# Optimization experiments

Measured on AMD Instinct MI355X. Metric: run time of the kernel, lower is better.

Reference implementation:

```python
"""Hybrid bidirectional encoder trunk: DEPTH layers of a Griffin-style gated parallel-branch token mixer.

Each layer runs, in order:
  1. a macaron half-step SwiGLU FFN;
  2. three parallel bidirectional token mixers on one RMSNorm-ed input:
     differential attention, multi-head latent attention, and windowed GQA with a sink logit;
  3. a 4-head cross-attention into the memory tokens;
  4. a second half-step SwiGLU FFN.
A final RMSNorm is applied after the last layer.

Inputs:
  x (BATCH, SEQ, D_MODEL) float32
  mem (BATCH, 256, D_MODEL) float32
  positions (BATCH, SEQ) int32
  per-layer weights stacked on a leading DEPTH axis.
Output: (BATCH, SEQ, D_MODEL).
"""
import math
import jax, jax.numpy as jnp
from jax import lax
import numpy as np

D_MODEL = 2048
BATCH = 1
SEQ = 8192
DEPTH = 4

BLOCK = 128
DIFF_HEADS = 8
DIFF_QK_DIM = 64
DIFF_V_DIM = 2 * DIFF_QK_DIM
MLA_HEADS = 8
MLA_Q_RANK = 512
MLA_KV_RANK = 512
MLA_NOPE = 128
MLA_ROPE = 64
MLA_V = 128
GQA_HEADS = 8
GQA_KV_HEADS = 2
GQA_GROUP = GQA_HEADS // GQA_KV_HEADS
GQA_DIM = 128
WINDOW = 128
N_BRANCH = 3
BRANCH_WIDTH = 1024
MEM_LEN = 256
XA_HEADS = 4
XA_DIM = 128
D_FF = 5632
ROPE_THETA = 10000.0
EPS = 1e-6
DIFF_SUBLN_EPS = 1e-5
NEG_INF = -1e30

DIFF_Q_COLS = DIFF_HEADS * 2 * DIFF_QK_DIM
DIFF_K_COLS = DIFF_HEADS * 2 * DIFF_QK_DIM
DIFF_V_COLS = DIFF_HEADS * DIFF_V_DIM
GQA_Q_COLS = GQA_HEADS * GQA_DIM
GQA_KV_COLS = GQA_KV_HEADS * GQA_DIM
IN_WIDTHS = (DIFF_Q_COLS, DIFF_K_COLS, DIFF_V_COLS, MLA_Q_RANK, MLA_KV_RANK, MLA_ROPE,
             GQA_Q_COLS, GQA_KV_COLS, GQA_KV_COLS)
D_IN = sum(IN_WIDTHS)
IN_SPLITS = tuple(int(v) for v in np.cumsum(IN_WIDTHS)[:-1])


def rms_norm(x, g, eps=EPS):
    xf = x.astype(jnp.float32)
    y = xf * lax.rsqrt(jnp.mean(xf * xf, axis=-1, keepdims=True) + eps)
    return (y * g.astype(jnp.float32)).astype(x.dtype)


def rope_tables(positions, dim):
    inv = ROPE_THETA ** (-jnp.arange(0, dim, 2, dtype=jnp.float32) / dim)
    ang = positions.astype(jnp.float32)[..., None] * inv
    return jnp.cos(ang), jnp.sin(ang)


def apply_rope(x, cos, sin):
    shape = cos.shape[:2] + (1,) * (x.ndim - 3) + cos.shape[-1:]
    c = cos.reshape(shape).astype(x.dtype)
    s = sin.reshape(shape).astype(x.dtype)
    x1, x2 = jnp.split(x, 2, axis=-1)
    return jnp.concatenate([x1 * c - x2 * s, x2 * c + x1 * s], axis=-1)


def to_query_blocks(t):
    b, s = t.shape[:2]
    t = t.reshape((b, s // BLOCK, BLOCK) + t.shape[2:])
    return jnp.moveaxis(t, 1, 0)


def from_query_blocks(t):
    t = jnp.moveaxis(t, 0, 1)
    return t.reshape((t.shape[0], t.shape[1] * t.shape[2]) + t.shape[3:])


def swiglu(x, w_gu, w_down):
    g, u = jnp.split(x @ w_gu, 2, axis=-1)
    return (jax.nn.silu(g) * u) @ w_down


def diff_attention(q, k, v, lam, sub_g, lambda_init):
    scale = DIFF_QK_DIM ** -0.5

    def block(qb):
        s = jnp.einsum('bqhcd,bkhcd->bhcqk', qb, k).astype(jnp.float32) * scale
        p = jax.nn.softmax(s, axis=-1)
        w = p[:, :, 0] - lam * p[:, :, 1]
        return jnp.einsum('bhqk,bkhd->bqhd', w.astype(v.dtype), v)

    o = from_query_blocks(lax.map(block, to_query_blocks(q)))
    o = rms_norm(o, sub_g, eps=DIFF_SUBLN_EPS) * (1.0 - lambda_init)
    return o.reshape(o.shape[:2] + (DIFF_HEADS * DIFF_V_DIM,))


def mla_attention(c_q, c_kv, k_rope, g_q, g_kv, w_uq, w_ukv, cos, sin):
    b, s = c_q.shape[:2]
    q = (rms_norm(c_q, g_q) @ w_uq).reshape(b, s, MLA_HEADS, MLA_NOPE + MLA_ROPE)
    q_nope = q[..., :MLA_NOPE]
    q_rope = apply_rope(q[..., MLA_NOPE:], cos, sin)
    kv = (rms_norm(c_kv, g_kv) @ w_ukv).reshape(b, s, MLA_HEADS, MLA_NOPE + MLA_V)
    k_nope = kv[..., :MLA_NOPE]
    v = kv[..., MLA_NOPE:]
    k_r = apply_rope(k_rope, cos, sin)
    scale = (MLA_NOPE + MLA_ROPE) ** -0.5

    def block(qs):
        qn, qr = qs
        sc = (jnp.einsum('bqhd,bkhd->bhqk', qn, k_nope).astype(jnp.float32)
              + jnp.einsum('bqhr,bkr->bhqk', qr, k_r).astype(jnp.float32)) * scale
        p = jax.nn.softmax(sc, axis=-1)
        return jnp.einsum('bhqk,bkhd->bqhd', p.astype(v.dtype), v)

    o = from_query_blocks(lax.map(block, (to_query_blocks(q_nope), to_query_blocks(q_rope))))
    return o.reshape(b, s, MLA_HEADS * MLA_V)


def window_gqa(q, k, v, sink):
    b, s = q.shape[:2]
    nb = s // BLOCK
    qb = q.reshape(b, nb, BLOCK, GQA_KV_HEADS, GQA_GROUP, GQA_DIM)

    def band(t):
        tb = t.reshape(b, nb, BLOCK, GQA_KV_HEADS, GQA_DIM)
        tp = jnp.pad(tb, ((0, 0), (1, 1), (0, 0), (0, 0), (0, 0)))
        return jnp.concatenate([tp[:, :-2], tp[:, 1:-1], tp[:, 2:]], axis=2)

    kb, vb = band(k), band(v)
    sc = jnp.einsum('bnqhgd,bnkhd->bnhgqk', qb, kb).astype(jnp.float32) * (GQA_DIM ** -0.5)
    r = jnp.arange(BLOCK)[:, None]
    c = jnp.arange(3 * BLOCK)[None, :]
    rel = c - BLOCK - r
    kpos = jnp.arange(nb)[:, None, None] * BLOCK - BLOCK + c
    valid = (jnp.abs(rel) <= WINDOW)[None] & (kpos >= 0) & (kpos < s)
    sc = jnp.where(valid[None, :, None, None], sc, NEG_INF)
    sink_col = jnp.broadcast_to(
        sink.astype(jnp.float32).reshape(1, 1, GQA_KV_HEADS, GQA_GROUP, 1, 1), sc.shape[:-1] + (1,))
    p = jax.nn.softmax(jnp.concatenate([sc, sink_col], axis=-1), axis=-1)[..., :-1]
    o = jnp.einsum('bnhgqk,bnkhd->bnqhgd', p.astype(v.dtype), vb)
    return o.reshape(b, s, GQA_HEADS * GQA_DIM)


def memory_cross_attention(hn, memn, wq, wkv, wo):
    b, s = hn.shape[:2]
    m = memn.shape[1]
    q = (hn @ wq).reshape(b, s, XA_HEADS, XA_DIM)
    kv = (memn @ wkv).reshape(b, m, 2, XA_HEADS, XA_DIM)
    sc = jnp.einsum('bqhd,bkhd->bhqk', q, kv[:, :, 0]).astype(jnp.float32) * (XA_DIM ** -0.5)
    p = jax.nn.softmax(sc, axis=-1)
    o = jnp.einsum('bhqk,bkhd->bqhd', p.astype(hn.dtype), kv[:, :, 1])
    return o.reshape(b, s, XA_HEADS * XA_DIM) @ wo


def setup_inputs(seed: int = 0) -> dict:
    key = jax.random.key(seed)
    ks = jax.random.split(key, 32)
    f32 = jnp.float32

    def w(k, shape, fan_in):
        return jax.random.normal(k, shape, f32) * (fan_in ** -0.5)

    def gain(k, shape):
        return 1.0 + 0.02 * jax.random.normal(k, shape, f32)

    L, D = DEPTH, D_MODEL
    return {
        'x': jax.random.normal(ks[0], (BATCH, SEQ, D), f32),
        'mem': jax.random.normal(ks[1], (BATCH, MEM_LEN, D), f32),
        'positions': jnp.broadcast_to(jnp.arange(SEQ, dtype=jnp.int32), (BATCH, SEQ)),
        'ffn1_norm': gain(ks[2], (L, D)),
        'ffn1_w_gu': w(ks[3], (L, D, 2 * D_FF), D),
        'ffn1_w_down': w(ks[4], (L, D_FF, D), D_FF),
        'mix_norm': gain(ks[5], (L, D)),
        'w_in': w(ks[6], (L, D, D_IN), D),
        'diff_lambda': 0.1 * jax.random.normal(ks[7], (L, 4, DIFF_QK_DIM), f32),
        'diff_subln': gain(ks[8], (L, DIFF_V_DIM)),
        'mla_q_norm': gain(ks[9], (L, MLA_Q_RANK)),
        'mla_kv_norm': gain(ks[10], (L, MLA_KV_RANK)),
        'mla_w_uq': w(ks[11], (L, MLA_Q_RANK, MLA_HEADS * (MLA_NOPE + MLA_ROPE)), MLA_Q_RANK),
        'mla_w_ukv': w(ks[12], (L, MLA_KV_RANK, MLA_HEADS * (MLA_NOPE + MLA_V)), MLA_KV_RANK),
        'gqa_sink': 0.5 * jax.random.normal(ks[13], (L, GQA_HEADS), f32),
        'w_branch': w(ks[14], (L, N_BRANCH, BRANCH_WIDTH, D), BRANCH_WIDTH),
        'w_gate': w(ks[15], (L, D, N_BRANCH * D), D),
        'b_gate': 0.02 * jax.random.normal(ks[16], (L, N_BRANCH * D), f32),
        'w_o': w(ks[17], (L, D, D), D),
        'xa_norm': gain(ks[18], (L, D)),
        'mem_norm': gain(ks[19], (L, D)),
        'xa_wq': w(ks[20], (L, D, XA_HEADS * XA_DIM), D),
        'xa_wkv': w(ks[21], (L, D, 2 * XA_HEADS * XA_DIM), D),
        'xa_wo': w(ks[22], (L, XA_HEADS * XA_DIM, D), XA_HEADS * XA_DIM),
        'ffn2_norm': gain(ks[23], (L, D)),
        'ffn2_w_gu': w(ks[24], (L, D, 2 * D_FF), D),
        'ffn2_w_down': w(ks[25], (L, D_FF, D), D_FF),
        'final_norm': gain(ks[26], (D,)),
    }


def reference(x, mem, positions, ffn1_norm, ffn1_w_gu, ffn1_w_down, mix_norm, w_in,
              diff_lambda, diff_subln, mla_q_norm, mla_kv_norm, mla_w_uq, mla_w_ukv,
              gqa_sink, w_branch, w_gate, b_gate, w_o, xa_norm, mem_norm, xa_wq, xa_wkv,
              xa_wo, ffn2_norm, ffn2_w_gu, ffn2_w_down, final_norm):
    b, s, d = x.shape
    cos64, sin64 = rope_tables(positions, DIFF_QK_DIM)
    cos128, sin128 = rope_tables(positions, GQA_DIM)
    h = x
    for l in range(DEPTH):
        lambda_init = 0.8 - 0.6 * math.exp(-0.3 * l)
        h = h + 0.5 * swiglu(rms_norm(h, ffn1_norm[l]), ffn1_w_gu[l], ffn1_w_down[l])

        u = rms_norm(h, mix_norm[l])
        dq, dk, dv, cq, ckv, kr, gq, gk, gv = jnp.split(u @ w_in[l], IN_SPLITS, axis=-1)

        dq = apply_rope(dq.reshape(b, s, DIFF_HEADS, 2, DIFF_QK_DIM), cos64, sin64)
        dk = apply_rope(dk.reshape(b, s, DIFF_HEADS, 2, DIFF_QK_DIM), cos64, sin64)
        dv = dv.reshape(b, s, DIFF_HEADS, DIFF_V_DIM)
        lp = diff_lambda[l].astype(jnp.float32)
        lam = jnp.exp(jnp.sum(lp[0] * lp[1])) - jnp.exp(jnp.sum(lp[2] * lp[3])) + lambda_init
        o_diff = diff_attention(dq, dk, dv, lam, diff_subln[l], lambda_init)

        o_mla = mla_attention(cq, ckv, kr, mla_q_norm[l], mla_kv_norm[l],
                              mla_w_uq[l], mla_w_ukv[l], cos64, sin64)

        gq = apply_rope(gq.reshape(b, s, GQA_HEADS, GQA_DIM), cos128, sin128)
        gk = apply_rope(gk.reshape(b, s, GQA_KV_HEADS, GQA_DIM), cos128, sin128)
        gv = gv.reshape(b, s, GQA_KV_HEADS, GQA_DIM)
        o_gqa = window_gqa(gq, gk, gv, gqa_sink[l])

        branches = jnp.stack([o_diff, o_mla, o_gqa], axis=2)
        gate = jax.nn.sigmoid((u @ w_gate[l] + b_gate[l]).astype(jnp.float32))
        gate = gate.astype(u.dtype).reshape(b, s, N_BRANCH, d)
        merged = jnp.sum(jnp.einsum('bsne,ned->bsnd', branches, w_branch[l]) * gate, axis=2)
        h = h + merged @ w_o[l]

        h = h + memory_cross_attention(rms_norm(h, xa_norm[l]), rms_norm(mem, mem_norm[l]),
                                       xa_wq[l], xa_wkv[l], xa_wo[l])

        h = h + 0.5 * swiglu(rms_norm(h, ffn2_norm[l]), ffn2_w_gu[l], ffn2_w_down[l])
    return rms_norm(h, final_norm)
```

## Files before the change

### kernel.hip

```cpp
#include <hip/hip_runtime.h>
#include <cstdio>
#include <cmath>
#include <cstdint>
#ifndef MK_PER_PHASE
#define MK_PER_PHASE 0
#endif
#ifndef MK_ONLY
#define MK_ONLY -1
#endif
#ifndef MK_DUP
#define MK_DUP -1
#endif
namespace pg8 {
#define PG8_LAS __attribute__((address_space(3)))
typedef unsigned short bf16_t;
typedef short bf16x8 __attribute__((ext_vector_type(8)));
typedef float f32x4 __attribute__((ext_vector_type(4)));
typedef unsigned u32x4 __attribute__((ext_vector_type(4)));
constexpr int BM = 256, BK = 64, HALF = 128, HTB = HALF * BK * 2, STAGE_BYTES = 8 * HTB, NXCD = 8, WGM = 8;

__host__ __device__ __forceinline__ int lds_byte(int r, int c) { const int st = (r >> 4) * 2 + (c >> 5), rr = r & 15, cc = c & 31, ob = rr * 64 + cc * 2; return st * 1024 + (ob ^ (((ob >> 9) & 1) << 5)); }
__host__ __device__ __forceinline__ void stage_rc(int b, int& R, int& C) { const int st = b / 1024, sb = b % 1024, swz = sb ^ (((sb >> 9) & 1) << 5); R = (st >> 1) * 16 + swz / 64; C = (st & 1) * 32 + (swz % 64) / 2; }
__host__ __device__ __forceinline__ int perm32(int rho) { const int n = rho >> 4, i = rho & 15; return 8 * (i >> 2) + 4 * n + (i & 3); }

// ... 256 lines not shown
                }
                if (pn >= 12 && pn < 16) { ss += __shfl_xor(ss, 16); ss += __shfl_xor(ss, 32);
                    if (fq == 0) rss_add(rssm + (pn >= 14 ? S : 0) + row, ss); } }
    }
};
struct EpiMlaUp {
    static constexpr bool PERM = true, CHAIN = false;
    bf16_t *QM, *KM, *VM; const float2* cs64; const rss_t* rssm;
    __device__ __forceinline__ void operator()(f32x4 (&acc)[2][2][4][2], const Unit& u, int wr, int wc, int fr, int fq) const {
        const int c8 = wc * 32 + 8 * fq;
        if (u.pm < 32) {
            const int row0 = u.pm * 256 + wr * 64 + fr;
#pragma unroll
            for (int bj = 0; bj < 2; ++bj) { const int col = u.pn * 256 + bj * 128 + c8, p = col % 192; const bool rp = p >= 128; const int a = rp ? ((p - 128) >> 3) : 0;
#pragma unroll
                for (int ai = 0; ai < 2; ++ai)
#pragma unroll
                    for (int m = 0; m < 4; ++m) { const int row = row0 + ai * 128 + m * 16; const float rs = rss_rstd(rssm + row, 1.f / 512.f); f32x4 v0 = acc[ai][bj][m][0] * rs, v1 = acc[ai][bj][m][1] * rs;
                        if (rp) rope8(v0, v1, cs64 + (size_t)row * 32 + a * 4);
                        *(u32x4*)(QM + (size_t)row * 1536 + col) = pack8(v0, v1); } }
        } else {
            const int row0 = (u.pm - 32) * 256 + wr * 64 + fr, h = u.pn - 6;
#pragma unroll
            for (int ai = 0; ai < 2; ++ai)
#pragma unroll
                for (int m = 0; m < 4; ++m) { const int row = row0 + ai * 128 + m * 16; const float rs = rss_rstd(rssm + S + row, 1.f / 512.f);
                    *(u32x4*)(KM + (size_t)row * 1536 + h * 192 + c8) = pack8(acc[ai][0][m][0] * rs, acc[ai][0][m][1] * rs);
                    *(u32x4*)(VM + (size_t)row * 1024 + h * 128 + c8) = pack8(acc[ai][1][m][0] * rs, acc[ai][1][m][1] * rs); }
        }
    }
};
struct EpiBranch {
    static constexpr bool PERM = true, CHAIN = true;
    const bf16_t* GATE; bf16_t* MG;
    __device__ __forceinline__ bool keep(const Unit& u) const { return (u.pm >> 5) < 2; }
    __device__ __forceinline__ void operator()(f32x4 (&acc)[2][2][4][2], const Unit& u, int wr, int wc, int fr, int fq) const {
        const int n = u.pm >> 5, row0 = (u.pm & 31) * 256 + wr * 64 + fr, col0 = (u.pn - 8 * n) * 256 + wc * 32 + 8 * fq;
#pragma unroll
        for (int ai = 0; ai < 2; ++ai)
#pragma unroll
            for (int m = 0; m < 4; ++m) { const int row = row0 + ai * 128 + m * 16;
#pragma unroll
                for (int bj = 0; bj < 2; ++bj) { const int col = col0 + bj * 128;
                    f32x4 g0, g1; unpack8(*(const u32x4*)(GATE + (size_t)row * 6144 + n * 2048 + col), g0, g1);
                    if (n < 2) { f32x4 h0, h1; unpack8(*(const u32x4*)(GATE + (size_t)row * 6144 + (n + 1) * 2048 + col), h0, h1);
#pragma unroll
                        for (int j = 0; j < 4; ++j) { acc[ai][bj][m][0][j] *= g0[j] * __builtin_amdgcn_rcpf(h0[j]); acc[ai][bj][m][1][j] *= g1[j] * __builtin_amdgcn_rcpf(h1[j]); }
                    } else *(u32x4*)(MG + (size_t)row * D + col) = pack8(acc[ai][bj][m][0] * g0, acc[ai][bj][m][1] * g1);
                } }
    }
};

struct MlaOrder {
    int G, c;
    __device__ bool next(int i, Unit& u) const { const int L = i * G + c; if (L < 192) { u.pm = L & 31; u.pn = L >> 5; return true; } if (L < 448) { const int l2 = L - 192; u.pm = 32 + (l2 & 31); u.pn = 6 + (l2 >> 5); return true; } return false; }
    __device__ __forceinline__ void a_ready(const Unit&) const {}
    __device__ __forceinline__ void done(const Unit&) const {}
};
struct BranchOrder {
    pg8::StaticOrder so;
    __device__ bool next(int i, Unit& u) const { const int t = i / 3, n = i - 3 * t; if (!so.map(t * so.G + so.c, u)) return false; u.pm += 32 * n; u.pn += 8 * n; return true; }
    __device__ __forceinline__ void a_ready(const Unit&) const {}
    __device__ __forceinline__ void done(const Unit&) const {}
};
struct KvxOrder {
    int G, c;
    __device__ bool next(int i, Unit& u) const { const int L = i * G + c; if (L >= 16) return false; u.pm = L >> 2; u.pn = L; return true; }
    __device__ __forceinline__ void a_ready(const Unit&) const {}
    __device__ __forceinline__ void done(const Unit&) const {}
};
}
namespace at {
typedef unsigned short bf16;
using bf16x8 = __attribute__((ext_vector_type(8))) short;
using s16x4  = __attribute__((ext_vector_type(4))) short;
using f32x16 = __attribute__((ext_vector_type(16))) float;
using u32x4  = __attribute__((ext_vector_type(4))) unsigned;
constexpr int KVBLK = 64, SHM_V = KVBLK * 128 * 2;
constexpr float THR = 8.f;
#define AT_SBAR() __builtin_amdgcn_sched_barrier(0)
#ifndef AT_GRP
#define AT_GRP 0
#endif
__device__ __forceinline__ int crow(int r, int hi) { return (r & 3) + 8 * (r >> 2) + 4 * hi; }
__device__ __forceinline__ unsigned cvtpk(float lo, float hi) { unsigned r; asm volatile("v_cvt_pk_bf16_f32 %0, %1, %2" : "=v"(r) : "v"(lo), "v"(hi)); return r; }

template <bool WIN>
__device__ __forceinline__ void partialSM(f32x16& p0, f32x16& p1, float& m_reg, float& mn, float& alpha, float C, float thr_raw, int krel, int hi) {
  if (WIN) {
#pragma unroll
    for (int r = 0; r < 16; ++r) { const int d0 = krel + crow(r, hi), d1 = d0 + 32;
      if (d0 > 128 || d0 < -128) p0[r] = -1e30f; if (d1 > 128 || d1 < -128) p1[r] = -1e30f; }
  }
  float pmax = p0[0];
#pragma unroll
  for (int r = 1; r < 16; ++r) pmax = fmaxf(pmax, p0[r]);
#pragma unroll
  for (int r = 0; r < 16; ++r) pmax = fmaxf(pmax, p1[r]);
  { auto rr = __builtin_amdgcn_permlane32_swap(__float_as_uint(pmax), __float_as_uint(pmax), false, false);
    pmax = fmaxf(__uint_as_float(rr[0]), __uint_as_float(rr[1])); }
  if (__builtin_expect(__all(pmax - m_reg <= thr_raw), 1)) { mn = m_reg; alpha = 1.f; }
  else { mn = fmaxf(m_reg, pmax); alpha = __builtin_amdgcn_exp2f((m_reg - mn) * C); m_reg = mn; }
  const float mnC = -mn * C;
#pragma unroll
  for (int r = 0; r < 16; ++r) p0[r] = fmaf(p0[r], C, mnC);
#pragma unroll
  for (int r = 0; r < 16; ++r) p1[r] = fmaf(p1[r], C, mnC);
#pragma unroll
  for (int r = 0; r < 16; ++r) p0[r] = __builtin_amdgcn_exp2f(p0[r]);
}
__device__ __forceinline__ void finishSM(f32x16& p0, f32x16& p1, float alpha, float& l_reg, bf16x8& pa0, bf16x8& pa1, bf16x8& pa2, bf16x8& pa3) {
#pragma unroll
  for (int r = 0; r < 16; ++r) p1[r] = __builtin_amdgcn_exp2f(p1[r]);
  float ps = 0;
#pragma unroll
  for (int r = 0; r < 16; ++r) ps += p0[r];
#pragma unroll
  for (int r = 0; r < 16; ++r) ps += p1[r];
  { auto rr = __builtin_amdgcn_permlane32_swap(__float_as_uint(ps), __float_as_uint(ps), false, false);
    ps = __uint_as_float(rr[0]) + __uint_as_float(rr[1]); }
  l_reg = l_reg * alpha + ps;
#define AT_PK4(P, BASE, OUT) do { unsigned a0 = cvtpk(P[BASE + 0], P[BASE + 1]), a1 = cvtpk(P[BASE + 2], P[BASE + 3]);   \
    unsigned b0 = cvtpk(P[BASE + 4], P[BASE + 5]), b1 = cvtpk(P[BASE + 6], P[BASE + 7]);                              \
    auto r0 = __builtin_amdgcn_permlane32_swap(a0, b0, false, false); auto r1 = __builtin_amdgcn_permlane32_swap(a1, b1, false, false); \
    u32x4 w = {r0[0], r1[0], r0[1], r1[1]}; OUT = *reinterpret_cast<bf16x8*>(&w); } while (0)
  AT_PK4(p0, 0, pa0); AT_PK4(p0, 8, pa1); AT_PK4(p1, 0, pa2); AT_PK4(p1, 8, pa3);
#undef AT_PK4
}
template <int DQK> __device__ __forceinline__ int kswz_x(int row) { return DQK == 128 ? (row & 15) : ((row >> 1) & 7); }
template <int DQK> __device__ __forceinline__ int kswz(int row, int colB) { return row * (DQK * 2) + (colB ^ (kswz_x<DQK>(row) << 4)); }
template <int DQK, int QL, int GRP>
__device__ __forceinline__ void qkt(f32x16& p0, f32x16& p1, int ks  , const int (&kb)[8], const bf16x8* qr, int qa, int r32, int hi) {
  typedef const __attribute__((address_space(3))) bf16x8* lp;
  p0 = f32x16{}; p1 = f32x16{};
  if (QL > 0) asm volatile("" : "+v"(qa));
#pragma unroll
  for (int d0 = 0; d0 < DQK / 16; ++d0) { const int g = d0 >> 2, e = d0 & 3;
    const int ka = DQK == 128 ? kb[e + 4 * g] : kb[e] + g * 128;
    const bf16x8 b0 = *(lp)(uintptr_t)(unsigned)(ks + ka);
    const bf16x8 b1 = *(lp)(uintptr_t)(unsigned)(ks + ka + 32 * DQK * 2);
    bf16x8 q;
    if (d0 < DQK / 16 - QL) q = qr[d0]; else q = *(lp)(uintptr_t)(unsigned)(qa + (d0 - (DQK / 16 - QL)) * 1024);
    p0 = __builtin_amdgcn_mfma_f32_32x32x16_bf16(b0, q, p0, 0, 0, 0);
    p1 = __builtin_amdgcn_mfma_f32_32x32x16_bf16(b1, q, p1, 0, 0, 0);
    if (GRP > 0 && (d0 % (GRP > 0 ? GRP : 1)) == (GRP > 0 ? GRP : 1) - 1) AT_SBAR(); }
}
__device__ __forceinline__ int v_st(int k, int c) { const int kk = (k & ~0xC) | ((k & 4) << 1) | ((k & 8) >> 1); return ((kk >> 3) * 4 + (c >> 5)) * 512 + ((kk & 7) * 32 + (c & 31)) * 2; }
__device__ __forceinline__ int v_rd_base(int lane) { return ((lane & 3) << 3) | (((lane >> 2) & 3) << 6) | (((lane >> 4) & 1) << 5) | (((lane >> 5) & 1) << 8); }
constexpr int v_rd_off(int d0, int ks, int half) { return d0 * 512 + ks * 4096 + half * 2048; }
template <int OFF> __device__ __forceinline__ s16x4 tr_read(int vb) {
  s16x4 r; asm volatile("ds_read_b64_tr_b16 %0, %1 offset:%2" : "=&v"(r) : "v"(vb), "i"(OFF) : "memory"); return r;
}
template <int D0> __device__ __forceinline__ void pv_one(f32x16& od, int vb, bf16x8 pa0, bf16x8 pa1, bf16x8 pa2, bf16x8 pa3) {
  const s16x4 l0 = tr_read<v_rd_off(D0, 0, 0)>(vb), h0 = tr_read<v_rd_off(D0, 0, 1)>(vb), l1 = tr_read<v_rd_off(D0, 1, 0)>(vb), h1 = tr_read<v_rd_off(D0, 1, 1)>(vb);
  const s16x4 l2 = tr_read<v_rd_off(D0, 2, 0)>(vb), h2 = tr_read<v_rd_off(D0, 2, 1)>(vb), l3 = tr_read<v_rd_off(D0, 3, 0)>(vb), h3 = tr_read<v_rd_off(D0, 3, 1)>(vb);
  asm volatile("s_waitcnt lgkmcnt(0)" ::: "memory"); AT_SBAR();
#define AT_PK(L, H) (bf16x8){L[0], L[1], L[2], L[3], H[0], H[1], H[2], H[3]}
  od = __builtin_amdgcn_mfma_f32_32x32x16_bf16(pa0, AT_PK(l0, h0), od, 0, 0, 0);
  od = __builtin_amdgcn_mfma_f32_32x32x16_bf16(pa1, AT_PK(l1, h1), od, 0, 0, 0);
  od = __builtin_amdgcn_mfma_f32_32x32x16_bf16(pa2, AT_PK(l2, h2), od, 0, 0, 0);
  od = __builtin_amdgcn_mfma_f32_32x32x16_bf16(pa3, AT_PK(l3, h3), od, 0, 0, 0);
#undef AT_PK
}
__device__ __forceinline__ void pv_d0(f32x16* o, int vb, bf16x8 pa0, bf16x8 pa1, bf16x8 pa2, bf16x8 pa3) {
  pv_one<0>(o[0], vb, pa0, pa1, pa2, pa3); pv_one<1>(o[1], vb, pa0, pa1, pa2, pa3); pv_one<2>(o[2], vb, pa0, pa1, pa2, pa3); pv_one<3>(o[3], vb, pa0, pa1, pa2, pa3);
}

template <int DQK, bool WIN, int SDEPTH, int QL = 0>
__device__ __forceinline__ void attn_core(const bf16* __restrict__ Qb, int ldq, const bf16* __restrict__ Kh, int ldk, const bf16* __restrict__ Vh, int ldv,
                                          int NT, float C, float thr_raw, float m_init, float l_init, int qrel0, char* lds, f32x16 (&o)[4], float (&rli)[16]) {
  constexpr int SHM_K = KVBLK * DQK * 2, CPR = DQK / 8, NKC = DQK / 64;
  int tid = threadIdx.x; asm volatile("" : "+v"(tid));
  const int wid = tid >> 6, lane = tid & 63, r32 = lane & 31, hi = lane >> 5;
  char* V_lds = lds; char* K_lds = lds + 2 * SHM_V;
  float* ws = (float*)(lds + 2 * SHM_V + 2 * SHM_K) + wid * 64; float* li_l = ws; float* al_l = ws + 32;
  float m_reg = m_init, l_reg = l_init; bf16x8 qr[DQK / 16 - QL];
  char* qlds = lds + 2 * SHM_V + 2 * SHM_K + 2048 + wid * 4096 + lane * 16;
#pragma unroll
  for (int d = 0; d < 4; ++d) o[d] = f32x16{};
  const bf16* Qw = Qb + (long)(wid * 32 + r32) * ldq + hi * 8;
#pragma unroll
  for (int d0 = 0; d0 < DQK / 16 - QL; ++d0) qr[d0] = *reinterpret_cast<const bf16x8*>(Qw + d0 * 16);
  const int qme = qrel0 + wid * 32 + r32;
  const int sr = tid >> 4, sc = (tid & 15) * 8, vst0 = v_st(sr, sc), vst1 = v_st(32 + sr, sc);
  const unsigned vgo0 = (unsigned)(sr * ldv + sc) * 2u, vgo1 = vgo0 + 64u * (unsigned)ldv;
  unsigned kgo[NKC]; int klo[NKC];
#pragma unroll
  for (int i = 0; i < NKC; ++i) { const int id = tid + 512 * i, row = id / CPR, ch = id % CPR; kgo[i] = (unsigned)(row * ldk + ch * 8) * 2u; klo[i] = kswz<DQK>(row, ch * 16); }
  const int vb0 = (int)(uintptr_t)V_lds + v_rd_base(lane);
  const int ksa = (int)(uintptr_t)K_lds, qa0 = (int)(uintptr_t)qlds; int kb[8];
#pragma unroll
  for (int e = 0; e < 8; ++e) kb[e] = (DQK == 128 || e < 4) ? kswz<DQK>(r32, ((((e & 3) << 1) | hi) + 8 * (e >> 2)) << 4) : 0;
  struct { bf16x8 vs0, vs1, ks[NKC]; } sr_[SDEPTH];
#define AT_SLOAD(i, k0) do { const char* vb_ = (const char*)Vh + (size_t)(k0) * (size_t)ldv * 2; const char* kb_ = (const char*)Kh + (size_t)(k0) * (size_t)ldk * 2; \
    sr_[i].vs0 = *reinterpret_cast<const bf16x8*>(vb_ + vgo0); sr_[i].vs1 = *reinterpret_cast<const bf16x8*>(vb_ + vgo1); \
    _Pragma("unroll") for (int _c = 0; _c < NKC; ++_c) sr_[i].ks[_c] = *reinterpret_cast<const bf16x8*>(kb_ + kgo[_c]); } while (0)
#define AT_SWRITE(b, i) do { *(bf16x8*)(V_lds + (b) * SHM_V + vst0) = sr_[i].vs0; *(bf16x8*)(V_lds + (b) * SHM_V + vst1) = sr_[i].vs1; \
    _Pragma("unroll") for (int _c = 0; _c < NKC; ++_c) *(bf16x8*)(K_lds + (b) * SHM_K + klo[_c]) = sr_[i].ks[_c]; } while (0)
#define AT_SWAIT() do { if constexpr (SDEPTH == 2) asm volatile("s_waitcnt vmcnt(%0)" :: "n"(2 + NKC) : "memory"); else asm volatile("s_waitcnt vmcnt(0)" ::: "memory"); } while (0)
#define AT_RESC(a) do { if (__any((a) < 1.f)) { if (hi == 0) al_l[r32] = (a); asm volatile("s_waitcnt lgkmcnt(0)" ::: "memory"); \
    _Pragma("unroll") for (int d = 0; d < 4; ++d) _Pragma("unroll") for (int r = 0; r < 16; ++r) o[d][r] *= al_l[crow(r, hi)]; } } while (0)
  f32x16 pA0, pA1, pB0, pB1; float mnA, mnB, alA, alB; bf16x8 pa0, pa1, pa2, pa3;
  constexpr int SE = 0, SO = SDEPTH - 1;
  __syncthreads();
#pragma unroll
  for (int d0 = 0; d0 < QL; ++d0) *reinterpret_cast<bf16x8*>(qlds + d0 * 1024) = *reinterpret_cast<const bf16x8*>(Qw + (DQK / 16 - QL + d0) * 16);
  AT_SLOAD(SE, 0); asm volatile("s_waitcnt vmcnt(0)" ::: "memory"); AT_SWRITE(0, SE); __syncthreads();
  qkt<DQK, QL, AT_GRP>(pA0, pA1, ksa, kb, qr, qa0, r32, hi); partialSM<WIN>(pA0, pA1, m_reg, mnA, alA, C, thr_raw, 0 - qme, hi);
  AT_SLOAD(SO, KVBLK); if constexpr (SDEPTH == 2) { if (2 < NT) AT_SLOAD(SE, 2 * KVBLK); }
  if (SDEPTH == 2 && 2 < NT) AT_SWAIT(); else asm volatile("s_waitcnt vmcnt(0)" ::: "memory");
  AT_SWRITE(1, SO); __syncthreads();
  for (int j = 1; j + 1 < NT; j += 2) {
    AT_SBAR(); qkt<DQK, QL, AT_GRP>(pB0, pB1, ksa + SHM_K, kb, qr, qa0, r32, hi);
    finishSM(pA0, pA1, alA, l_reg, pa0, pa1, pa2, pa3); AT_SBAR();
    AT_SLOAD(SO, (j + SDEPTH) * KVBLK); AT_SBAR();
    pv_d0(o, vb0, pa0, pa1, pa2, pa3); partialSM<WIN>(pB0, pB1, m_reg, mnB, alB, C, thr_raw, j * KVBLK - qme, hi);
    __syncthreads(); AT_SWAIT(); AT_SWRITE(0, SE);
    AT_RESC(alB); __syncthreads();
    AT_SBAR(); qkt<DQK, QL, AT_GRP>(pA0, pA1, ksa, kb, qr, qa0, r32, hi);
    finishSM(pB0, pB1, alB, l_reg, pa0, pa1, pa2, pa3); AT_SBAR();
    if (SDEPTH == 1 || j + 3 < NT) AT_SLOAD(SE, (j + 1 + SDEPTH) * KVBLK); AT_SBAR();
    pv_d0(o, vb0 + SHM_V, pa0, pa1, pa2, pa3); partialSM<WIN>(pA0, pA1, m_reg, mnA, alA, C, thr_raw, (j + 1) * KVBLK - qme, hi);
    __syncthreads(); if (SDEPTH == 1 || j + 3 < NT) AT_SWAIT(); else asm volatile("s_waitcnt vmcnt(0)" ::: "memory");
    AT_SWRITE(1, SO);
    AT_RESC(alA); __syncthreads();
  }
  AT_SBAR(); qkt<DQK, QL, AT_GRP>(pB0, pB1, ksa + SHM_K, kb, qr, qa0, r32, hi);
  finishSM(pA0, pA1, alA, l_reg, pa0, pa1, pa2, pa3); AT_SBAR();
  pv_d0(o, vb0, pa0, pa1, pa2, pa3); partialSM<WIN>(pB0, pB1, m_reg, mnB, alB, C, thr_raw, (NT - 1) * KVBLK - qme, hi);
  __syncthreads(); AT_RESC(alB);
  finishSM(pB0, pB1, alB, l_reg, pa0, pa1, pa2, pa3); AT_SBAR();
  pv_d0(o, vb0 + SHM_V, pa0, pa1, pa2, pa3);
  if (hi == 0) li_l[r32] = l_reg; asm volatile("s_waitcnt lgkmcnt(0)" ::: "memory");
#pragma unroll
  for (int r = 0; r < 16; ++r) rli[r] = __builtin_amdgcn_rcpf(li_l[crow(r, hi)]);
#undef AT_SLOAD
#undef AT_SWRITE
#undef AT_SWAIT
#undef AT_RESC
}
template <int DQK, bool WIN>
__device__ __forceinline__ void attn_core1(const bf16* __restrict__ Qb, int ldq, const bf16* __restrict__ Kh, int ldk, const bf16* __restrict__ Vh, int ldv,
                                           int NT, float C, float thr_raw, float m_init, float l_init, int qrel0, char* lds, f32x16 (&o)[4], float (&rli)[16]) {
  constexpr int SHM_K = KVBLK * DQK * 2, CPR = DQK / 8, NKC = DQK / 64;
  int tid = threadIdx.x; asm volatile("" : "+v"(tid));
  const int wid = tid >> 6, lane = tid & 63, r32 = lane & 31, hi = lane >> 5;
  char* V_lds = lds; char* K_lds = lds + 2 * SHM_V;
  float* ws = (float*)(lds + 2 * SHM_V + 2 * SHM_K) + wid * 64; float* li_l = ws; float* al_l = ws + 32;
  float m_reg = m_init, l_reg = l_init; bf16x8 qr[DQK / 16];
// ... 248 lines not shown
__device__ __forceinline__ void cvt_matrix(const float* W, int ldw, int K, int Nd, bf16_t* WT, int kind, const float* gain, LAS float* scr, int gw, int NGW, int lane) {
    const int nblk = Nd / 32, items = (K / 64) * nblk;
    const int l8 = lane & 7, r8 = lane >> 3;
    f32x4 v[8];
    int it = gw;
#define CVT_LOAD(item) do { const int kb_ = (item) / nblk, nb_ = (item) - kb_ * nblk; const int sc_ = srccol(kind, 32 * nb_ + 4 * l8); \
        const float* wp_ = W + (size_t)(64 * kb_ + r8) * ldw + (sc_ >= 0 ? sc_ : 0); \
        _Pragma("unroll") for (int i = 0; i < 8; ++i) { v[i] = *(const f32x4*)(wp_ + (size_t)(8 * i) * ldw); if (sc_ < 0) v[i] = (f32x4){0.f, 0.f, 0.f, 0.f}; } } while (0)
    if (it < items) CVT_LOAD(it);
    while (it < items) {
        const int kb = it / nblk, nb = it - kb * nblk, k0 = 64 * kb, n0 = 32 * nb;
#pragma unroll
        for (int i = 0; i < 8; ++i) { const int kk = 8 * i + r8; f32x4 x = v[i]; if (gain) x = x * gain[k0 + kk];
            LAS float* d = scr + kk * 33 + 4 * l8; d[0] = x[0]; d[1] = x[1]; d[2] = x[2]; d[3] = x[3]; }
        const int nit = it + NGW;
        if (nit < items) CVT_LOAD(nit);
        LDS_WAIT(); asm volatile("" ::: "memory");
#pragma unroll
        for (int j = 0; j < 4; ++j) { const int n = r8 + 8 * j; const LAS float* s = scr + (8 * l8) * 33 + n;
            v4u o; o.x = pg8::cvt_pk_bf16(s[0 * 33], s[1 * 33]); o.y = pg8::cvt_pk_bf16(s[2 * 33], s[3 * 33]); o.z = pg8::cvt_pk_bf16(s[4 * 33], s[5 * 33]); o.w = pg8::cvt_pk_bf16(s[6 * 33], s[7 * 33]);
            *(v4u*)(WT + (size_t)(n0 + n) * K + k0 + 8 * l8) = o; }
        LDS_WAIT(); asm volatile("" ::: "memory");
        it = nit;
    }
#undef CVT_LOAD
}
__device__ __forceinline__ void norm_row_bf16(const float* xrow, const float* g, bf16_t* orow, int lane) {
    const f32x4* xr = (const f32x4*)xrow + lane; const f32x4* gr = (const f32x4*)g + lane;
    f32x4 v[8]; float s = 0.f;
#pragma unroll
    for (int j = 0; j < 8; ++j) { v[j] = xr[64 * j]; s += (v[j][0] * v[j][0] + v[j][1] * v[j][1]) + (v[j][2] * v[j][2] + v[j][3] * v[j][3]); }
    const float r = rsqrtf(wave_sum(s) * (1.f / D) + 1e-6f);
    unsigned long long* o8 = (unsigned long long*)orow + lane;
#pragma unroll
    for (int j = 0; j < 8; ++j) { const f32x4 gg = gr[64 * j]; o8[64 * j] = (unsigned long long)pk2(v[j][0] * r * gg[0], v[j][1] * r * gg[1]) | ((unsigned long long)pk2(v[j][2] * r * gg[2], v[j][3] * r * gg[3]) << 32); }
}
__device__ __forceinline__ void norm_row_f32(const float* xrow, const float* g, float* orow, int lane) {
    const f32x4* xr = (const f32x4*)xrow + lane; const f32x4* gr = (const f32x4*)g + lane;
    f32x4 v[8]; float s = 0.f;
#pragma unroll
    for (int j = 0; j < 8; ++j) { v[j] = xr[64 * j]; s += (v[j][0] * v[j][0] + v[j][1] * v[j][1]) + (v[j][2] * v[j][2] + v[j][3] * v[j][3]); }
    const float r = rsqrtf(wave_sum(s) * (1.f / D) + 1e-6f);
    f32x4* o = (f32x4*)orow + lane;
#pragma unroll
    for (int j = 0; j < 8; ++j) o[64 * j] = v[j] * r * gr[64 * j];
}
__device__ __forceinline__ void norm_phase(const float* H, const float* g, bf16_t* AN, int gw, int NGW, int lane) {
    for (int m = gw; m < S; m += NGW) norm_row_bf16(H + (size_t)m * D, g, AN + (size_t)m * D, lane);
}
__device__ __forceinline__ void mla_norm_phase(const bf16_t* CQR, const bf16_t* CKVR, const float* gq, const float* gkv, bf16_t* ACQ, int gw, int NGW, int lane) {
    for (int m = gw; m < 2 * S; m += NGW) {
        const bool kv = m >= S; const int row = kv ? m - S : m;
        const bf16_t* src = (kv ? CKVR : CQR) + (size_t)row * 512 + lane * 8; const float* g = (kv ? gkv : gq) + lane * 8;
        f32x4 v0, v1; unpack8(*(const u32x4*)src, v0, v1);
        const float s = (v0[0] * v0[0] + v0[1] * v0[1]) + (v0[2] * v0[2] + v0[3] * v0[3]) + (v1[0] * v1[0] + v1[1] * v1[1]) + (v1[2] * v1[2] + v1[3] * v1[3]);
        const float r = rsqrtf(wave_sum(s) * (1.f / 512.f) + 1e-6f);
        const f32x4 g0 = *(const f32x4*)g, g1 = *(const f32x4*)(g + 4);
        *(u32x4*)(ACQ + (size_t)m * 512 + lane * 8) = pack8(v0 * r * g0, v1 * r * g1);
    }
}

#ifndef SD_DIFF
#define SD_DIFF 2
#endif
#ifndef QL_MLA
#define QL_MLA 4
#endif
#ifndef SD_MLA
#define SD_MLA 1
#endif
#ifndef SD_GQA
#define SD_GQA 1
#endif
#ifndef SD_X
#define SD_X 2
#endif
constexpr float C_DIFF = 0.125f * LOG2E, C_MLA = 0.07216878364870323f * LOG2E, C_128 = 0.08838834764831845f * LOG2E;
__device__ __forceinline__ void diff_unit(const bf16_t* QD, const bf16_t* KD, const bf16_t* VD, float* atmp, bf16_t* OB0, const float* subln, float lam, float one_m_li, int h, int qb, char* lds) {
    int tid = threadIdx.x; asm volatile("" : "+v"(tid));
    const int lane = tid & 63, r32 = lane & 31;
    at::f32x16 o[4]; float rli[16];
    f32x4* tp = (f32x4*)(atmp + ((size_t)blockIdx.x * 512 + tid) * 64);
    for (int c = 0; c < 2; ++c) {
        at::attn_core<64, false, SD_DIFF>(QD + (size_t)qb * 256 * 1024 + (2 * h + c) * 64, 1024, KD + (2 * h + c) * 64, 1024, VD + h * 128, 1024, S / 64, C_DIFF, at::THR / 0.125f, -1e30f, 0.f, 0, lds, o, rli);
        if (c == 0) {
#pragma unroll
            for (int d0 = 0; d0 < 4; ++d0)
#pragma unroll
                for (int r4 = 0; r4 < 4; ++r4) tp[d0 * 4 + r4] = (f32x4){o[d0][4 * r4] * rli[4 * r4], o[d0][4 * r4 + 1] * rli[4 * r4 + 1], o[d0][4 * r4 + 2] * rli[4 * r4 + 2], o[d0][4 * r4 + 3] * rli[4 * r4 + 3]};
        }
    }
    float ss[16];
#pragma unroll
    for (int r = 0; r < 16; ++r) ss[r] = 0.f;
#pragma unroll
    for (int d0 = 0; d0 < 4; ++d0) {
#pragma unroll
        for (int r4 = 0; r4 < 4; ++r4) { const f32x4 t = tp[d0 * 4 + r4];
#pragma unroll
            for (int j = 0; j < 4; ++j) { const int r = 4 * r4 + j; const float v = t[j] - lam * (o[d0][r] * rli[r]); o[d0][r] = v; ss[r] += v * v; } }
        asm volatile("" ::: "memory"); }
#pragma unroll
    for (int r = 0; r < 16; ++r) { float s = ss[r]; s += __shfl_xor(s, 1); s += __shfl_xor(s, 2); s += __shfl_xor(s, 4); s += __shfl_xor(s, 8); s += __shfl_xor(s, 16);
        rli[r] = rsqrtf(s * (1.f / 128.f) + 1e-5f) * one_m_li; }
#pragma unroll
    for (int d0 = 0; d0 < 4; ++d0) { const float g = subln[d0 * 32 + r32];
#pragma unroll
        for (int r = 0; r < 16; ++r) o[d0][r] *= g; }
    at::store_o(OB0 + (size_t)qb * 256 * 1024 + h * 128, 1024, o, rli);
}
__device__ __forceinline__ void mla_unit(const bf16_t* QM, const bf16_t* KM, const bf16_t* VM, bf16_t* OB1, int h, int qb, char* lds) {
    at::f32x16 o[4]; float rli[16];
    at::attn_core1<192, false>(QM + (size_t)qb * 256 * 1536 + h * 192, 1536, KM + h * 192, 1536, VM + h * 128, 1024, S / 64, C_MLA, at::THR / 0.07216878364870323f, -1e30f, 0.f, 0, lds, o, rli);
    at::store_o(OB1 + (size_t)qb * 256 * 1024 + h * 128, 1024, o, rli);
}
__device__ __forceinline__ void gqa_unit(const bf16_t* QG, const bf16_t* KG, const bf16_t* VG, bf16_t* OB2, const float* sink, int h, int qb, char* lds) {
    at::f32x16 o[4]; float rli[16];
    int k0 = qb * 256 - 128; if (k0 < 0) k0 = 0; int k1 = qb * 256 + 384; if (k1 > S) k1 = S;
    const int kvh = h >> 2;
    at::attn_core<128, true, SD_GQA>(QG + (size_t)qb * 256 * 1024 + h * 128, 1024, KG + (size_t)k0 * 256 + kvh * 128, 256, VG + (size_t)k0 * 256 + kvh * 128, 256, (k1 - k0) / 64, C_128,
                             at::THR / 0.08838834764831845f, sink[h] / 0.08838834764831845f, 1.f, qb * 256 - k0, lds, o, rli);
    at::store_o(OB2 + (size_t)qb * 256 * 1024 + h * 128, 1024, o, rli);
}
__device__ __forceinline__ void xattn_unit(const bf16_t* QX, const bf16_t* KVX, bf16_t* OX, int h, int qb, char* lds) {
    at::f32x16 o[4]; float rli[16];
    at::attn_core<128, false, SD_X>(QX + (size_t)qb * 256 * 512 + h * 128, 512, KVX + h * 128, 1024, KVX + 512 + h * 128, 1024, MEMLEN / 64, C_128, at::THR / 0.08838834764831845f, -1e30f, 0.f, 0, lds, o, rli);
    at::store_o(OX + (size_t)qb * 256 * 512 + h * 128, 512, o, rli);
}

constexpr int PH_PER_LAYER = 12, N_PHASES = 2 + DEPTH * PH_PER_LAYER + 1;

__device__ __forceinline__ unsigned char* ldptr(volatile LAS unsigned* PT, int i) {
    const unsigned lo = PT[2 * i], hi = PT[2 * i + 1];
    return (unsigned char*)(((unsigned long long)(unsigned)__builtin_amdgcn_readfirstlane((int)hi) << 32) | (unsigned)__builtin_amdgcn_readfirstlane((int)lo));
}
#define PIN(i) ((const float*)ldptr(PT, (i)))
#define WSP(T, off) ((T*)(ws + (off)))
#define PHASE_BEGIN() int tid = threadIdx.x; asm volatile("" : "+v"(tid)); const int lane = tid & 63, wave = __builtin_amdgcn_readfirstlane(tid >> 6), gw = bx * NWAVES + wave; \
    unsigned char* ws = ldptr(PT, 29); (void)lane; (void)gw; (void)ws

__device__ __forceinline__ bool in_rng(int k, int lo, int hi) { asm volatile("" : "+s"(k)); return lo <= k && k < hi; }
__global__ void __launch_bounds__(NWAVES * 64, 2) mega(Args args) {
    extern __shared__ __attribute__((aligned(16))) unsigned char lds_raw[];
    LAS unsigned char* lds = (LAS unsigned char*)lds_raw;
    volatile LAS unsigned* MISC = (volatile LAS unsigned*)(lds + MISC_OFF);
    volatile LAS unsigned* PT = (volatile LAS unsigned*)(lds + MISC_OFF + 256);
    const int G = gridDim.x, bx = blockIdx.x, NGW = G * NWAVES;
    for (int u = threadIdx.x; u < (LDS_BYTES - RING_BYTES) / 4; u += NWAVES * 64) ((LAS unsigned*)(lds + RING_BYTES))[u] = 0u;
    __syncthreads();
    if (threadIdx.x == 0) {
#define PT_SET(i, p) do { const unsigned long long v_ = (unsigned long long)(p); PT[2 * (i)] = (unsigned)v_; PT[2 * (i) + 1] = (unsigned)(v_ >> 32); } while (0)
        PT_SET(0, args.in[0]); PT_SET(1, args.in[1]); PT_SET(2, args.in[2]); PT_SET(3, args.in[3]); PT_SET(4, args.in[4]); PT_SET(5, args.in[5]); PT_SET(6, args.in[6]);
        PT_SET(7, args.in[7]); PT_SET(8, args.in[8]); PT_SET(9, args.in[9]); PT_SET(10, args.in[10]); PT_SET(11, args.in[11]); PT_SET(12, args.in[12]); PT_SET(13, args.in[13]);
        PT_SET(14, args.in[14]); PT_SET(15, args.in[15]); PT_SET(16, args.in[16]); PT_SET(17, args.in[17]); PT_SET(18, args.in[18]); PT_SET(19, args.in[19]); PT_SET(20, args.in[20]);
        PT_SET(21, args.in[21]); PT_SET(22, args.in[22]); PT_SET(23, args.in[23]); PT_SET(24, args.in[24]); PT_SET(25, args.in[25]); PT_SET(26, args.in[26]); PT_SET(27, args.in[27]);
        PT_SET(28, args.out); PT_SET(29, args.ws);
#undef PT_SET
    }
    __syncthreads();
#if MK_PER_PHASE
#define GRID_BAR() do { } while (0)
#else
    XcdBarrier bar = xcd_barrier_post((unsigned*)(args.ws + WS_CTL) + CW_BAR, MISC + 8);
#define GRID_BAR() xcd_barrier(bar)
#endif
    const int lo = args.ph_lo, hi = args.ph_hi;
#define IN(k) in_rng((k), lo, hi)
#define PH_ON(j) (MK_ONLY < 0 || MK_ONLY == (j))
#define BOTH(k) (IN(k) && IN((k) + 1))

    if (PH_ON(0) && IN(0)) {
        PHASE_BEGIN();
        LAS float* scr = (LAS float*)(lds + wave * 16384);
        bf16_t* LW = WSP(bf16_t, WS_LW); bf16_t* WXKV = WSP(bf16_t, WS_WXKV); bf16_t* MEMN = WSP(bf16_t, WS_MEMN);
        for (int rep = 0; rep < (MK_DUP == 100 ? 2 : 1); ++rep)
        for (int l = 0; l < DEPTH; ++l) {
            bf16_t* lw = LW + (size_t)l * LW_ELEMS;
            cvt_matrix(PIN(4) + (size_t)l * D * 2 * DFF, 2 * DFF, D, 2 * DFF, lw + LW_GU1, 1, PIN(3) + (size_t)l * D, scr, gw, NGW, lane);
            cvt_matrix(PIN(5) + (size_t)l * DFF * D, D, DFF, D, lw + LW_DN1, 0, nullptr, scr, gw, NGW, lane);
            cvt_matrix(PIN(7) + (size_t)l * D * DIN, DIN, D, 5888, lw + LW_IN, 2, PIN(6) + (size_t)l * D, scr, gw, NGW, lane);
            cvt_matrix(PIN(16) + (size_t)l * D * 3 * D, 3 * D, D, 3 * D, lw + LW_IN + (size_t)5888 * D, 0, PIN(6) + (size_t)l * D, scr, gw, NGW, lane);
            cvt_matrix(PIN(12) + (size_t)l * 512 * 1536, 1536, 512, 1536, lw + LW_UQKV, 3, PIN(10) + (size_t)l * 512, scr, gw, NGW, lane);
            cvt_matrix(PIN(13) + (size_t)l * 512 * 2048, 2048, 512, 2048, lw + LW_UQKV + (size_t)1536 * 512, 0, PIN(11) + (size_t)l * 512, scr, gw, NGW, lane);
            for (int n = 0; n < 3; ++n) cvt_matrix(PIN(15) + ((size_t)l * 3 + n) * 1024 * D, D, 1024, D, lw + LW_BR + (size_t)n * D * 1024, 0, nullptr, scr, gw, NGW, lane);
            cvt_matrix(PIN(18) + (size_t)l * D * D, D, D, D, lw + LW_WO, 0, nullptr, scr, gw, NGW, lane);
            cvt_matrix(PIN(21) + (size_t)l * D * 512, 512, D, 512, lw + LW_XQ, 0, PIN(19) + (size_t)l * D, scr, gw, NGW, lane);
            cvt_matrix(PIN(22) + (size_t)l * D * 1024, 1024, D, 1024, WXKV + (size_t)l * 1024 * D, 0, nullptr, scr, gw, NGW, lane);
            cvt_matrix(PIN(23) + (size_t)l * 512 * D, D, 512, D, lw + LW_XO, 0, nullptr, scr, gw, NGW, lane);
            cvt_matrix(PIN(25) + (size_t)l * D * 2 * DFF, 2 * DFF, D, 2 * DFF, lw + LW_GU2, 1, PIN(24) + (size_t)l * D, scr, gw, NGW, lane);
            cvt_matrix(PIN(26) + (size_t)l * DFF * D, D, DFF, D, lw + LW_DN2, 0, nullptr, scr, gw, NGW, lane);
            for (int m = gw; m < MEMLEN; m += NGW) norm_row_bf16(PIN(1) + (size_t)m * D, PIN(20) + (size_t)l * D, MEMN + ((size_t)l * MEMLEN + m) * D, lane);
        }
        { float2* CS64 = WSP(float2, WS_CS64); float2* CS128 = WSP(float2, WS_CS128); const int* pos = (const int*)PIN(2);
          for (int idx = bx * 512 + tid; idx < S * 96; idx += G * 512) {
            const int s = idx / 96, j = idx - 96 * s; const int dim = j < 32 ? 64 : 128, i = j < 32 ? j : j - 32;
            const float inv = powf(10000.0f, -((float)(2 * i) / (float)dim)); const float ang = (float)pos[s] * inv;
            const float2 v = make_float2(cosf(ang), sinf(ang));
            if (j < 32) CS64[s * 32 + i] = v; else CS128[s * 64 + i] = v; } }
        { const float* x = PIN(0); float* H = WSP(float, WS_H); bf16_t* AN = WSP(bf16_t, WS_AN); rss_t* RSS0 = (rss_t*)(ws + WS_CTL + CTL_RSS);
          for (int m = gw; m < S; m += NGW) {
            const f32x4* xr = (const f32x4*)(x + (size_t)m * D) + lane; f32x4* hr = (f32x4*)(H + (size_t)m * D) + lane; unsigned long long* o8 = (unsigned long long*)(AN + (size_t)m * D) + lane; float s = 0.f;
#pragma unroll
            for (int j = 0; j < 8; ++j) { const f32x4 v = xr[64 * j]; hr[64 * j] = v; s += (v[0] * v[0] + v[1] * v[1]) + (v[2] * v[2] + v[3] * v[3]);
                o8[64 * j] = (unsigned long long)pg8::cvt_pk_bf16(v[0], v[1]) | ((unsigned long long)pg8::cvt_pk_bf16(v[2], v[3]) << 32); }
            s = wave_sum(s); if (lane == 0) RSS0[m] = (rss_t)(s * RSS_SCALE + 0.5f); } }
        if (BOTH(0)) GRID_BAR();
    }
    if (PH_ON(1) && IN(1)) {
        PHASE_BEGIN();
// ... 131 lines not shown
```

Measured before the change: 11.15 ms.

## Software-pipeline K and V LDS reads in attention and route all units through attn_core1

QK^T now prefetches the next K fragment from LDS while the current MFMAs issue, and PV double-buffers the transposed V fragments across the four output column blocks using partial lgkmcnt waits. The diff, GQA and cross-attention units switch from attn_core with a stage-depth template to attn_core1, the variant MLA already used. The aim is to hide LDS read latency behind matrix instructions, at the cost of more live vector registers, which could cut occupancy or cause spills.

```diff
diff --git a/kernel.hip b/kernel.hip
--- a/kernel.hip
+++ b/kernel.hip
@@ -362,6 +362,12 @@
 #ifndef AT_GRP
 #define AT_GRP 0
 #endif
+#ifndef AT_QPIPE
+#define AT_QPIPE 1
+#endif
+#ifndef AT_VPIPE
+#define AT_VPIPE 1
+#endif
 __device__ __forceinline__ int crow(int r, int hi) { return (r & 3) + 8 * (r >> 2) + 4 * hi; }
 __device__ __forceinline__ unsigned cvtpk(float lo, float hi) { unsigned r; asm volatile("v_cvt_pk_bf16_f32 %0, %1, %2" : "=v"(r) : "v"(lo), "v"(hi)); return r; }
 
@@ -414,6 +420,22 @@
   typedef const __attribute__((address_space(3))) bf16x8* lp;
   p0 = f32x16{}; p1 = f32x16{};
   if (QL > 0) asm volatile("" : "+v"(qa));
+#if AT_QPIPE
+  const int ka0 = DQK == 128 ? kb[0] : kb[0];
+  bf16x8 b0 = *(lp)(uintptr_t)(unsigned)(ks + ka0), b1 = *(lp)(uintptr_t)(unsigned)(ks + ka0 + 32 * DQK * 2);
+#pragma unroll
+  for (int d0 = 0; d0 < DQK / 16; ++d0) {
+    bf16x8 n0 = b0, n1 = b1;
+    if (d0 + 1 < DQK / 16) { const int g = (d0 + 1) >> 2, e = (d0 + 1) & 3; const int ka = DQK == 128 ? kb[e + 4 * g] : kb[e] + g * 128;
+      n0 = *(lp)(uintptr_t)(unsigned)(ks + ka); n1 = *(lp)(uintptr_t)(unsigned)(ks + ka + 32 * DQK * 2); }
+    bf16x8 q;
+    if (d0 < DQK / 16 - QL) q = qr[d0]; else q = *(lp)(uintptr_t)(unsigned)(qa + (d0 - (DQK / 16 - QL)) * 1024);
+    AT_SBAR();
+    p0 = __builtin_amdgcn_mfma_f32_32x32x16_bf16(b0, q, p0, 0, 0, 0);
+    p1 = __builtin_amdgcn_mfma_f32_32x32x16_bf16(b1, q, p1, 0, 0, 0);
+    AT_SBAR();
+    b0 = n0; b1 = n1; }
+#else
 #pragma unroll
   for (int d0 = 0; d0 < DQK / 16; ++d0) { const int g = d0 >> 2, e = d0 & 3;
     const int ka = DQK == 128 ? kb[e + 4 * g] : kb[e] + g * 128;
@@ -424,6 +446,7 @@
     p0 = __builtin_amdgcn_mfma_f32_32x32x16_bf16(b0, q, p0, 0, 0, 0);
     p1 = __builtin_amdgcn_mfma_f32_32x32x16_bf16(b1, q, p1, 0, 0, 0);
     if (GRP > 0 && (d0 % (GRP > 0 ? GRP : 1)) == (GRP > 0 ? GRP : 1) - 1) AT_SBAR(); }
+#endif
 }
 __device__ __forceinline__ int v_st(int k, int c) { const int kk = (k & ~0xC) | ((k & 4) << 1) | ((k & 8) >> 1); return ((kk >> 3) * 4 + (c >> 5)) * 512 + ((kk & 7) * 32 + (c & 31)) * 2; }
 __device__ __forceinline__ int v_rd_base(int lane) { return ((lane & 3) << 3) | (((lane >> 2) & 3) << 6) | (((lane >> 4) & 1) << 5) | (((lane >> 5) & 1) << 8); }
@@ -431,20 +454,42 @@
 template <int OFF> __device__ __forceinline__ s16x4 tr_read(int vb) {
   s16x4 r; asm volatile("ds_read_b64_tr_b16 %0, %1 offset:%2" : "=&v"(r) : "v"(vb), "i"(OFF) : "memory"); return r;
 }
+struct VFrag { s16x4 l0, h0, l1, h1, l2, h2, l3, h3; };
+template <int D0> __device__ __forceinline__ void pv_load(VFrag& f, int vb) {
+  f.l0 = tr_read<v_rd_off(D0, 0, 0)>(vb); f.h0 = tr_read<v_rd_off(D0, 0, 1)>(vb); f.l1 = tr_read<v_rd_off(D0, 1, 0)>(vb); f.h1 = tr_read<v_rd_off(D0, 1, 1)>(vb);
+  f.l2 = tr_read<v_rd_off(D0, 2, 0)>(vb); f.h2 = tr_read<v_rd_off(D0, 2, 1)>(vb); f.l3 = tr_read<v_rd_off(D0, 3, 0)>(vb); f.h3 = tr_read<v_rd_off(D0, 3, 1)>(vb);
+}
+#define AT_PK(L, H) (bf16x8){L[0], L[1], L[2], L[3], H[0], H[1], H[2], H[3]}
+__device__ __forceinline__ void pv_mma(f32x16& od, const VFrag& f, bf16x8 pa0, bf16x8 pa1, bf16x8 pa2, bf16x8 pa3) {
+  od = __builtin_amdgcn_mfma_f32_32x32x16_bf16(pa0, AT_PK(f.l0, f.h0), od, 0, 0, 0);
+  od = __builtin_amdgcn_mfma_f32_32x32x16_bf16(pa1, AT_PK(f.l1, f.h1), od, 0, 0, 0);
+  od = __builtin_amdgcn_mfma_f32_32x32x16_bf16(pa2, AT_PK(f.l2, f.h2), od, 0, 0, 0);
+  od = __builtin_amdgcn_mfma_f32_32x32x16_bf16(pa3, AT_PK(f.l3, f.h3), od, 0, 0, 0);
+}
 template <int D0> __device__ __forceinline__ void pv_one(f32x16& od, int vb, bf16x8 pa0, bf16x8 pa1, bf16x8 pa2, bf16x8 pa3) {
-  const s16x4 l0 = tr_read<v_rd_off(D0, 0, 0)>(vb), h0 = tr_read<v_rd_off(D0, 0, 1)>(vb), l1 = tr_read<v_rd_off(D0, 1, 0)>(vb), h1 = tr_read<v_rd_off(D0, 1, 1)>(vb);
-  const s16x4 l2 = tr_read<v_rd_off(D0, 2, 0)>(vb), h2 = tr_read<v_rd_off(D0, 2, 1)>(vb), l3 = tr_read<v_rd_off(D0, 3, 0)>(vb), h3 = tr_read<v_rd_off(D0, 3, 1)>(vb);
+  VFrag f; pv_load<D0>(f, vb);
   asm volatile("s_waitcnt lgkmcnt(0)" ::: "memory"); AT_SBAR();
-#define AT_PK(L, H) (bf16x8){L[0], L[1], L[2], L[3], H[0], H[1], H[2], H[3]}
-  od = __builtin_amdgcn_mfma_f32_32x32x16_bf16(pa0, AT_PK(l0, h0), od, 0, 0, 0);
-  od = __builtin_amdgcn_mfma_f32_32x32x16_bf16(pa1, AT_PK(l1, h1), od, 0, 0, 0);
-  od = __builtin_amdgcn_mfma_f32_32x32x16_bf16(pa2, AT_PK(l2, h2), od, 0, 0, 0);
-  od = __builtin_amdgcn_mfma_f32_32x32x16_bf16(pa3, AT_PK(l3, h3), od, 0, 0, 0);
+  pv_mma(od, f, pa0, pa1, pa2, pa3);
+}
+__device__ __forceinline__ void pv_d0(f32x16* o, int vb, bf16x8 pa0, bf16x8 pa1, bf16x8 pa2, bf16x8 pa3) {
+#if AT_VPIPE
+  VFrag fa, fb;
+  pv_load<0>(fa, vb); pv_load<1>(fb, vb);
+  asm volatile("s_waitcnt lgkmcnt(8)" ::: "memory"); AT_SBAR();
+  pv_mma(o[0], fa, pa0, pa1, pa2, pa3); AT_SBAR();
+  pv_load<2>(fa, vb);
+  asm volatile("s_waitcnt lgkmcnt(8)" ::: "memory"); AT_SBAR();
+  pv_mma(o[1], fb, pa0, pa1, pa2, pa3); AT_SBAR();
+  pv_load<3>(fb, vb);
+  asm volatile("s_waitcnt lgkmcnt(8)" ::: "memory"); AT_SBAR();
+  pv_mma(o[2], fa, pa0, pa1, pa2, pa3); AT_SBAR();
+  asm volatile("s_waitcnt lgkmcnt(0)" ::: "memory"); AT_SBAR();
+  pv_mma(o[3], fb, pa0, pa1, pa2, pa3);
+#else
+  pv_one<0>(o[0], vb, pa0, pa1, pa2, pa3); pv_one<1>(o[1], vb, pa0, pa1, pa2, pa3); pv_one<2>(o[2], vb, pa0, pa1, pa2, pa3); pv_one<3>(o[3], vb, pa0, pa1, pa2, pa3);
+#endif
+}
 #undef AT_PK
-}
-__device__ __forceinline__ void pv_d0(f32x16* o, int vb, bf16x8 pa0, bf16x8 pa1, bf16x8 pa2, bf16x8 pa3) {
-  pv_one<0>(o[0], vb, pa0, pa1, pa2, pa3); pv_one<1>(o[1], vb, pa0, pa1, pa2, pa3); pv_one<2>(o[2], vb, pa0, pa1, pa2, pa3); pv_one<3>(o[3], vb, pa0, pa1, pa2, pa3);
-}
 
 template <int DQK, bool WIN, int SDEPTH, int QL = 0>
 __device__ __forceinline__ void attn_core(const bf16* __restrict__ Qb, int ldq, const bf16* __restrict__ Kh, int ldk, const bf16* __restrict__ Vh, int ldv,
@@ -859,7 +904,7 @@
     at::f32x16 o[4]; float rli[16];
     f32x4* tp = (f32x4*)(atmp + ((size_t)blockIdx.x * 512 + tid) * 64);
     for (int c = 0; c < 2; ++c) {
-        at::attn_core<64, false, SD_DIFF>(QD + (size_t)qb * 256 * 1024 + (2 * h + c) * 64, 1024, KD + (2 * h + c) * 64, 1024, VD + h * 128, 1024, S / 64, C_DIFF, at::THR / 0.125f, -1e30f, 0.f, 0, lds, o, rli);
+        at::attn_core1<64, false>(QD + (size_t)qb * 256 * 1024 + (2 * h + c) * 64, 1024, KD + (2 * h + c) * 64, 1024, VD + h * 128, 1024, S / 64, C_DIFF, at::THR / 0.125f, -1e30f, 0.f, 0, lds, o, rli);
         if (c == 0) {
 #pragma unroll
             for (int d0 = 0; d0 < 4; ++d0)
@@ -895,13 +940,13 @@
     at::f32x16 o[4]; float rli[16];
     int k0 = qb * 256 - 128; if (k0 < 0) k0 = 0; int k1 = qb * 256 + 384; if (k1 > S) k1 = S;
     const int kvh = h >> 2;
-    at::attn_core<128, true, SD_GQA>(QG + (size_t)qb * 256 * 1024 + h * 128, 1024, KG + (size_t)k0 * 256 + kvh * 128, 256, VG + (size_t)k0 * 256 + kvh * 128, 256, (k1 - k0) / 64, C_128,
+    at::attn_core1<128, true>(QG + (size_t)qb * 256 * 1024 + h * 128, 1024, KG + (size_t)k0 * 256 + kvh * 128, 256, VG + (size_t)k0 * 256 + kvh * 128, 256, (k1 - k0) / 64, C_128,
                              at::THR / 0.08838834764831845f, sink[h] / 0.08838834764831845f, 1.f, qb * 256 - k0, lds, o, rli);
     at::store_o(OB2 + (size_t)qb * 256 * 1024 + h * 128, 1024, o, rli);
 }
 __device__ __forceinline__ void xattn_unit(const bf16_t* QX, const bf16_t* KVX, bf16_t* OX, int h, int qb, char* lds) {
     at::f32x16 o[4]; float rli[16];
-    at::attn_core<128, false, SD_X>(QX + (size_t)qb * 256 * 512 + h * 128, 512, KVX + h * 128, 1024, KVX + 512 + h * 128, 1024, MEMLEN / 64, C_128, at::THR / 0.08838834764831845f, -1e30f, 0.f, 0, lds, o, rli);
+    at::attn_core1<128, false>(QX + (size_t)qb * 256 * 512 + h * 128, 512, KVX + h * 128, 1024, KVX + 512 + h * 128, 1024, MEMLEN / 64, C_128, at::THR / 0.08838834764831845f, -1e30f, 0.f, 0, lds, o, rli);
     at::store_o(OX + (size_t)qb * 256 * 512 + h * 128, 512, o, rli);
 }
 
```

Measured after the change: 11.09 ms. Within noise of the previous version (-0.5%).
